# Performance work log

Measured on AMD Instinct MI355X. Metric: run time of the kernel, lower is better.

The kernel has to match this reference:

```python
"""Hybrid bidirectional encoder trunk (DEPTH layers) applied to two request batches with shared weights.

Each layer: pre-RMSNorm -> ONE combined input projection whose columns are partitioned into
[q | k | v | ssm-input | attention-gate | ssm-gate]. Branch A is a bidirectional S5-style MIMO
complex-diagonal state-space layer (32 groups of 16 channels, 64-dim complex state per group,
ZOH discretisation, associative scan forward and backward, sum of the two directions, + D*u, then
GELU and a GLU that projects to D_MODEL). Branch B is bidirectional grouped-query attention (16 q /
4 kv heads, head_dim 64) with per-head RMS-normalised q/k and 2-D axial rotary positions over the
token grid (row = t // GRID_W, col = t % GRID_W), swept in 128-query blocks, then projected to
D_MODEL. Branches are merged by per-channel sigmoid gates computed from the normalised input, then
one output projection adds to the residual. Then pre-RMSNorm squared-ReLU MLP (4*D_MODEL).

Inputs:  x_prompt (BATCH, SEQ, D_MODEL), x_sample (DEC_BATCH, DEC_SEQ, D_MODEL), weights stacked
         with a leading DEPTH axis.
Outputs: (y_prompt (BATCH, SEQ, D_MODEL), y_sample (DEC_BATCH, DEC_SEQ, D_MODEL)).
"""
import math
import jax, jax.numpy as jnp
from jax import lax

D_MODEL = 1024
BATCH = 16
SEQ = 4096
DEPTH = 2
DEC_BATCH = 2
DEC_SEQ = 8192

GRID_W = 64
N_Q_HEADS = 16
N_KV_HEADS = 4
HEAD_DIM = 64
Q_BLOCK = 128
ROPE_THETA = 10000.0
AXIS_DIM = HEAD_DIM // 2
Q_WIDTH = N_Q_HEADS * HEAD_DIM
KV_WIDTH = N_KV_HEADS * HEAD_DIM
SSM_WIDTH = 512
SSM_GROUP = 16
N_SSM_GROUPS = SSM_WIDTH // SSM_GROUP
SSM_STATE = 64
N_DIRECTIONS = 2
STEP_MIN = 1e-3
STEP_MAX = 1e-1
D_FF = 4 * D_MODEL
EPS = 1e-6
IN_WIDTH = Q_WIDTH + 2 * KV_WIDTH + SSM_WIDTH + 2 * D_MODEL
SPLIT_POINTS = (
    Q_WIDTH,
    Q_WIDTH + KV_WIDTH,
    Q_WIDTH + 2 * KV_WIDTH,
    Q_WIDTH + 2 * KV_WIDTH + SSM_WIDTH,
    Q_WIDTH + 2 * KV_WIDTH + SSM_WIDTH + D_MODEL,
)


def rms_norm(x, gain):
    xf = x.astype(jnp.float32)
    xf = xf * lax.rsqrt(jnp.mean(xf * xf, axis=-1, keepdims=True) + EPS)
    return (xf * gain.astype(jnp.float32)).astype(x.dtype)


def axial_rope_tables(seq_len):
    """cos/sin of shape (L, HEAD_DIM//2): first AXIS_DIM//2 pairs use the row index,
    the remaining pairs use the column index."""
    rows = seq_len // GRID_W
    row_idx = jnp.broadcast_to(jnp.arange(rows)[:, None], (rows, GRID_W)).reshape(seq_len)
    col_idx = jnp.broadcast_to(jnp.arange(GRID_W)[None, :], (rows, GRID_W)).reshape(seq_len)
    inv_freq = ROPE_THETA ** (-jnp.arange(0, AXIS_DIM, 2, dtype=jnp.float32) / AXIS_DIM)
    ang_r = row_idx.astype(jnp.float32)[:, None] * inv_freq[None, :]
    ang_c = col_idx.astype(jnp.float32)[:, None] * inv_freq[None, :]
    ang = jnp.concatenate([ang_r, ang_c], axis=-1)
    return jnp.cos(ang), jnp.sin(ang)


def apply_axial_rope(x, cos, sin):
    xf = x.astype(jnp.float32).reshape(*x.shape[:-1], HEAD_DIM // 2, 2)
    x1, x2 = xf[..., 0], xf[..., 1]
    c = cos[:, None, :]
    s = sin[:, None, :]
    out = jnp.stack([x1 * c - x2 * s, x1 * s + x2 * c], axis=-1).reshape(x.shape)
    return out.astype(x.dtype)


def gqa_attention(q, k, v):
    """Bidirectional GQA swept over 128-query blocks.
    q (B, L, Hq, Dh), k/v (B, L, Hkv, Dh) -> (B, L, Hq*Dh)."""
    b, l = q.shape[0], q.shape[1]
    rep = N_Q_HEADS // N_KV_HEADS
    n_blocks = l // Q_BLOCK
    qb = q.reshape(b, n_blocks, Q_BLOCK, N_KV_HEADS, rep, HEAD_DIM).transpose(1, 0, 2, 3, 4, 5)
    scale = HEAD_DIM ** -0.5

    def block(q_blk):
        s = jnp.einsum("bqgrd,bkgd->bgrqk", q_blk, k,
                       preferred_element_type=jnp.float32) * scale
        p = jax.nn.softmax(s, axis=-1)
        return jnp.einsum("bgrqk,bkgd->bqgrd", p.astype(v.dtype), v)

    o = lax.map(block, qb)
    return o.transpose(1, 0, 2, 3, 4, 5).reshape(b, l, Q_WIDTH)


def _linear_recurrence(e1, e2):
    a1, x1 = e1
    a2, x2 = e2
    return a1 * a2, a2 * x1 + x2


def s5_bidirectional(u, lam_re, lam_im, log_step, b_re, b_im, c_re, c_im, d_skip):
    """u (B, L, SSM_WIDTH); direction-stacked params: lam (2, G, P), log_step (2, G),
    b (2, G, P, 16), c (2, G, 16, P); d_skip (SSM_WIDTH,). Returns (B, L, SSM_WIDTH)."""
    bsz, l, _ = u.shape
    uf = u.astype(jnp.float32).reshape(bsz, l, N_SSM_GROUPS, SSM_GROUP)
    lam = lax.complex(lam_re.astype(jnp.float32), lam_im.astype(jnp.float32))
    step = jnp.exp(log_step.astype(jnp.float32))
    lam_bar = jnp.exp(lam * step[..., None])
    b = lax.complex(b_re.astype(jnp.float32), b_im.astype(jnp.float32))
    b_bar = ((lam_bar - 1.0) / lam)[..., None] * b
    c = lax.complex(c_re.astype(jnp.float32), c_im.astype(jnp.float32))

    def one_sequence(useq):
        ucx = useq.astype(jnp.complex64)
        outs = []
        for direction, rev in ((0, False), (1, True)):
            bu = jnp.einsum("gpc,lgc->lgp", b_bar[direction], ucx)
            a = jnp.broadcast_to(lam_bar[direction], bu.shape)
            _, h = lax.associative_scan(_linear_recurrence, (a, bu), reverse=rev, axis=0)
            outs.append(jnp.einsum("gcp,lgp->lgc", c[direction], h).real)
        return outs[0] + outs[1]

    y = lax.map(one_sequence, uf)
    y = y + d_skip.astype(jnp.float32).reshape(N_SSM_GROUPS, SSM_GROUP) * uf
    return y.reshape(bsz, l, SSM_WIDTH).astype(u.dtype)


def encoder_layer(x, cos, sin, norm_mix, w_in, q_norm, k_norm, w_attn_proj,
                  lam_re, lam_im, log_step, b_re, b_im, c_re, c_im, d_skip,
                  w_glu_a, w_glu_b, w_out, norm_mlp, w_ff1, w_ff2):
    bsz, l, _ = x.shape
    xn = rms_norm(x, norm_mix)
    proj = xn @ w_in
    q, k, v, u, g_attn, g_ssm = jnp.split(proj, SPLIT_POINTS, axis=-1)

    q = rms_norm(q.reshape(bsz, l, N_Q_HEADS, HEAD_DIM), q_norm)
    k = rms_norm(k.reshape(bsz, l, N_KV_HEADS, HEAD_DIM), k_norm)
    q = apply_axial_rope(q, cos, sin)
    k = apply_axial_rope(k, cos, sin)
    v = v.reshape(bsz, l, N_KV_HEADS, HEAD_DIM)
    attn_out = gqa_attention(q, k, v) @ w_attn_proj

    y = jax.nn.gelu(s5_bidirectional(u, lam_re, lam_im, log_step, b_re, b_im, c_re, c_im, d_skip))
    ssm_out = (y @ w_glu_a) * jax.nn.sigmoid(y @ w_glu_b)

    merged = jax.nn.sigmoid(g_attn) * attn_out + jax.nn.sigmoid(g_ssm) * ssm_out
    x = x + merged @ w_out

    h = rms_norm(x, norm_mlp)
    x = x + jnp.square(jax.nn.relu(h @ w_ff1)) @ w_ff2
    return x


def setup_inputs(seed: int = 0) -> dict:
    key = jax.random.key(seed)
    ks = jax.random.split(key, 24)
    f32 = jnp.float32

    def normal(k, shape, scale):
        return jax.random.normal(k, shape, f32) * scale

    n_idx = jnp.arange(SSM_STATE, dtype=f32)
    lam_shape = (DEPTH, N_DIRECTIONS, N_SSM_GROUPS, SSM_STATE)
    return {
        "x_prompt": jax.random.normal(ks[0], (BATCH, SEQ, D_MODEL), f32),
        "x_sample": jax.random.normal(ks[1], (DEC_BATCH, DEC_SEQ, D_MODEL), f32),
        "norm_mix": 1.0 + normal(ks[2], (DEPTH, D_MODEL), 0.02),
        "w_in": normal(ks[3], (DEPTH, D_MODEL, IN_WIDTH), D_MODEL ** -0.5),
        "q_norm": 1.0 + normal(ks[4], (DEPTH, HEAD_DIM), 0.02),
        "k_norm": 1.0 + normal(ks[5], (DEPTH, HEAD_DIM), 0.02),
        "w_attn_proj": normal(ks[6], (DEPTH, Q_WIDTH, D_MODEL), Q_WIDTH ** -0.5),
        "ssm_lambda_re": -0.5 + normal(ks[7], lam_shape, 0.01),
        "ssm_lambda_im": math.pi * n_idx + normal(ks[8], lam_shape, 0.01),
        "ssm_log_step": jax.random.uniform(ks[9], (DEPTH, N_DIRECTIONS, N_SSM_GROUPS), f32,
                                           math.log(STEP_MIN), math.log(STEP_MAX)),
        "ssm_b_re": normal(ks[10], (DEPTH, N_DIRECTIONS, N_SSM_GROUPS, SSM_STATE, SSM_GROUP), SSM_GROUP ** -0.5),
        "ssm_b_im": normal(ks[11], (DEPTH, N_DIRECTIONS, N_SSM_GROUPS, SSM_STATE, SSM_GROUP), SSM_GROUP ** -0.5),
        "ssm_c_re": normal(ks[12], (DEPTH, N_DIRECTIONS, N_SSM_GROUPS, SSM_GROUP, SSM_STATE), SSM_STATE ** -0.5),
        "ssm_c_im": normal(ks[13], (DEPTH, N_DIRECTIONS, N_SSM_GROUPS, SSM_GROUP, SSM_STATE), SSM_STATE ** -0.5),
        "ssm_d": normal(ks[14], (DEPTH, SSM_WIDTH), 1.0),
        "w_glu_a": normal(ks[15], (DEPTH, SSM_WIDTH, D_MODEL), SSM_WIDTH ** -0.5),
        "w_glu_b": normal(ks[16], (DEPTH, SSM_WIDTH, D_MODEL), SSM_WIDTH ** -0.5),
        "w_out": normal(ks[17], (DEPTH, D_MODEL, D_MODEL), D_MODEL ** -0.5),
        "norm_mlp": 1.0 + normal(ks[18], (DEPTH, D_MODEL), 0.02),
        "w_ff1": normal(ks[19], (DEPTH, D_MODEL, D_FF), D_MODEL ** -0.5),
        "w_ff2": normal(ks[20], (DEPTH, D_FF, D_MODEL), D_FF ** -0.5),
    }


def reference(x_prompt, x_sample, norm_mix, w_in, q_norm, k_norm, w_attn_proj,
              ssm_lambda_re, ssm_lambda_im, ssm_log_step, ssm_b_re, ssm_b_im,
              ssm_c_re, ssm_c_im, ssm_d, w_glu_a, w_glu_b, w_out, norm_mlp, w_ff1, w_ff2):
    def trunk(x):
        cos, sin = axial_rope_tables(x.shape[1])
        for i in range(DEPTH):
            x = encoder_layer(
                x, cos, sin, norm_mix[i], w_in[i], q_norm[i], k_norm[i], w_attn_proj[i],
                ssm_lambda_re[i], ssm_lambda_im[i], ssm_log_step[i], ssm_b_re[i], ssm_b_im[i],
                ssm_c_re[i], ssm_c_im[i], ssm_d[i], w_glu_a[i], w_glu_b[i], w_out[i],
                norm_mlp[i], w_ff1[i], w_ff2[i])
        return x

    y_prompt = trunk(x_prompt)
    y_sample = trunk(x_sample)
    return (y_prompt, y_sample)
```

## Files before the change

### kernel.hip

```cpp
#include <hip/hip_runtime.h>
#include <hip/hip_cooperative_groups.h>
#include <cstdio>
namespace cg = cooperative_groups;

typedef unsigned short u16;
typedef __attribute__((ext_vector_type(8))) short bf16x8;
typedef __attribute__((ext_vector_type(4))) float f32x4;
typedef __attribute__((ext_vector_type(16))) float f32x16;
typedef __attribute__((ext_vector_type(4))) unsigned u32x4;
typedef __attribute__((ext_vector_type(2))) unsigned u32x2;
typedef __attribute__((ext_vector_type(2))) float f32x2;
typedef __attribute__((ext_vector_type(2))) __bf16 bf16v2;

#define DI __device__ __forceinline__
#ifndef PROBE_MASK
#define PROBE_MASK 0
#endif
#ifndef STAGGER_SLEEP
#define STAGGER_SLEEP 0
#endif
#ifndef N_LAUNCH_MODE
#define N_LAUNCH_MODE 1
#endif

// ... 63 lines not shown
  s = 1.0 - r2 / (18.0 * 19.0);
  s = 1.0 - r2 / (16.0 * 17.0) * s;
  s = 1.0 - r2 / (14.0 * 15.0) * s;
  s = 1.0 - r2 / (12.0 * 13.0) * s;
  s = 1.0 - r2 / (10.0 * 11.0) * s;
  s = 1.0 - r2 / (8.0 * 9.0) * s;
  s = 1.0 - r2 / (6.0 * 7.0) * s;
  s = 1.0 - r2 / (4.0 * 5.0) * s;
  s = 1.0 - r2 / (2.0 * 3.0) * s;
  s *= r;
  c = 1.0 - r2 / (17.0 * 18.0);
  c = 1.0 - r2 / (15.0 * 16.0) * c;
  c = 1.0 - r2 / (13.0 * 14.0) * c;
  c = 1.0 - r2 / (11.0 * 12.0) * c;
  c = 1.0 - r2 / (9.0 * 10.0) * c;
  c = 1.0 - r2 / (7.0 * 8.0) * c;
  c = 1.0 - r2 / (5.0 * 6.0) * c;
  c = 1.0 - r2 / (3.0 * 4.0) * c;
  c = 1.0 - r2 / (1.0 * 2.0) * c;
  double s2 = 2.0 * s * c, c2 = c * c - s * s;
  *sn = 2.0 * s2 * c2; *cs = c2 * c2 - s2 * s2;
}

DI int opaque_tid() { int t = threadIdx.x; asm volatile("" : "+v"(t)); return t; }
DI const char* sgpr_ptr(const char* p) { asm("" : "+s"(p)); return p; }
#define WAIT_V(n) asm volatile("s_waitcnt vmcnt(" #n ")" ::: "memory")
#define WAIT_L(n) asm volatile("s_waitcnt lgkmcnt(" #n ")" ::: "memory")
#define BAR __builtin_amdgcn_s_barrier()
#define SCHED __builtin_amdgcn_sched_barrier(0)
#define GLDS(gp, lp) __builtin_amdgcn_global_load_lds((const unsigned*)(gp), (unsigned*)(lp), 16, 0, 0)

constexpr int GBK = 64, GHALF = 128, GHT = GHALF * GBK;
DI int lds_byte(int r, int c) {
  int st = (r >> 4) * 2 + (c >> 5), rr = r & 15, cc = c & 31, ob = rr * 64 + cc * 2;
  return st * 1024 + (ob ^ (((ob >> 9) & 1) << 5));
}
DI void stage_rc(int b, int& R, int& C) {
  int st = b / 1024, sb = b % 1024, swz = sb ^ (((sb >> 9) & 1) << 5);
  R = (st >> 1) * 16 + swz / 64; C = (st & 1) * 32 + (swz % 64) / 2;
}

typedef f32x4 AccT[2][2][4][2];

template <class Epi>
DI void gemm_tile(const u16* __restrict__ A, const u16* __restrict__ Bt, const int lda, const int ldb, const int gsB, const int tmB, const int K, Epi&& epi) {
  const int TID = opaque_tid();
// ... 117 lines not shown
  }
  __syncthreads();
}

DI void phase_prep_a(const P& p) {
  const int TID = opaque_tid();
  const int bid = blockIdx.x, nb = gridDim.x;
  for (int w = bid; w < 7680; w += nb) {
    int layer = w / 3840, r = w % 3840;
    const float* src; u16* dst; int K, N, tl; const float* gain = nullptr;
    if (r < 1024) { src = p.in[3] + (size_t)layer * 1024 * 4096; dst = (u16*)(p.ws + WS_WT_IN) + (size_t)layer * 4096 * 1024; K = 1024; N = 4096; tl = r; gain = p.in[2] + layer * 1024; }
    else if (r < 1280) { src = p.in[6] + (size_t)layer * 1024 * 1024; dst = (u16*)(p.ws + WS_WT_AP) + (size_t)layer * 1024 * 1024; K = 1024; N = 1024; tl = r - 1024; }
    else if (r < 1408) { src = p.in[15] + (size_t)layer * 512 * 1024; dst = (u16*)(p.ws + WS_WT_GA) + (size_t)layer * 1024 * 512; K = 512; N = 1024; tl = r - 1280; }
    else if (r < 1536) { src = p.in[16] + (size_t)layer * 512 * 1024; dst = (u16*)(p.ws + WS_WT_GB) + (size_t)layer * 1024 * 512; K = 512; N = 1024; tl = r - 1408; }
    else if (r < 1792) { src = p.in[17] + (size_t)layer * 1024 * 1024; dst = (u16*)(p.ws + WS_WT_OUT) + (size_t)layer * 1024 * 1024; K = 1024; N = 1024; tl = r - 1536; }
    else if (r < 2816) { src = p.in[19] + (size_t)layer * 1024 * 4096; dst = (u16*)(p.ws + WS_WT_FF1) + (size_t)layer * 4096 * 1024; K = 1024; N = 4096; tl = r - 1792; gain = p.in[18] + layer * 1024; }
    else { src = p.in[20] + (size_t)layer * 4096 * 1024; dst = (u16*)(p.ws + WS_WT_FF2) + (size_t)layer * 1024 * 4096; K = 4096; N = 1024; tl = r - 2816; }
    int ntn = N / 64;
    transpose_tile(src, N, dst, K, tl / ntn, tl % ntn, gain);
  }
  const int gtid = bid * 512 + TID, nth = nb * 512;
  float2* LP = (float2*)(p.ws + WS_LPOW);
  float2* BB = (float2*)(p.ws + WS_BBAR);
  for (int i = gtid; i < 8192; i += nth) {
    int lg = i >> 6;
    double step = exp((double)p.in[9][lg]);
    double lr = p.in[7][i], li = p.in[8][i];
    double zr = lr * step, zi = li * step;
    for (int tau = 0; tau <= 32; ++tau) {
      double e = exp(zr * tau), sn, cs;
      sincos_d(zi * tau, &sn, &cs);
      LP[(size_t)i * 33 + tau] = make_float2((float)(e * cs), (float)(e * sn));
    }
    double e = exp(zr), sn, cs;
    sincos_d(zi, &sn, &cs);
    double nr = e * cs - 1.0, ni = e * sn, den = lr * lr + li * li;
    double fr = (nr * lr + ni * li) / den, fi = (ni * lr - nr * li) / den;
    for (int ci = 0; ci < 16; ++ci) {
      double br = p.in[10][(size_t)i * 16 + ci], bi = p.in[11][(size_t)i * 16 + ci];
      BB[(size_t)i * 16 + ci] = make_float2((float)(fr * br - fi * bi), (float)(fr * bi + fi * br));
    }
  }
  float2* RP = (float2*)(p.ws + WS_ROPE);
  for (int i = gtid; i < 128 * 16; i += nth) {
    int pos = i >> 4, f = i & 15;
    double inv = exp(-(double)(2 * f) / 32.0 * 9.210340371976184);
    double sn, cs;
    sincos_d((double)pos * inv, &sn, &cs);
    RP[i] = make_float2((float)cs, (float)sn);
  }
}

DI void phase_prep_b(const P& p) {
  const int TID = opaque_tid();
  const int gtid = blockIdx.x * 512 + TID, nth = gridDim.x * 512;
  const float2* LP = (const float2*)(p.ws + WS_LPOW);
  const float2* BB = (const float2*)(p.ws + WS_BBAR);
  float* KT = (float*)(p.ws + WS_KTAB);
  const float* cre = p.in[12];
  const float* cim = p.in[13];
  for (int i = gtid; i < (1 << 20); i += nth) {
    int ci = i & 15, co = (i >> 4) & 15, tau = (i >> 8) & 31, lg = i >> 13;
    float s = 0.f;
    for (int pp = 0; pp < 64; ++pp) {
      float cr = cre[(size_t)(lg * 16 + co) * 64 + pp], cI = cim[(size_t)(lg * 16 + co) * 64 + pp];
      float2 l = LP[(size_t)(lg * 64 + pp) * 33 + tau];
      float2 b = BB[(size_t)(lg * 64 + pp) * 16 + ci];
      float xr = l.x * b.x - l.y * b.y, xi = l.x * b.y + l.y * b.x;
      s += cr * xr - cI * xi;
    }
    KT[i] = s;
  }
  u16* W1 = (u16*)(p.ws + WS_W1T);
  for (int i = gtid; i < (1 << 23); i += nth) {
    int k = i & 511, n = (i >> 9) & 255, g = (i >> 17) & 31, layer = i >> 22;
    int dir = n >> 7, pp = (n >> 1) & 63, ri = n & 1, s = k >> 4, ci = k & 15;
    int e = dir ? s : 31 - s;
    int lg = (layer * 2 + dir) * 32 + g;
    float2 l = LP[(size_t)(lg * 64 + pp) * 33 + e];
    float2 b = BB[(size_t)(lg * 64 + pp) * 16 + ci];
    float v = ri ? (l.x * b.y + l.y * b.x) : (l.x * b.x - l.y * b.y);
    W1[i] = f2bf(v);
  }
  u16* WY = (u16*)(p.ws + WS_WYT);
  for (int i = gtid; i < (1 << 23); i += nth) {
    int kk = i & 255, n = (i >> 8) & 511, g = (i >> 17) & 31, layer = i >> 22;
    int t = n >> 4, co = n & 15, dir = kk >> 7, pp = (kk >> 1) & 63, ri = kk & 1;
    int e = dir ? 32 - t : t + 1;
    int lg = (layer * 2 + dir) * 32 + g;
    float cr = cre[(size_t)(lg * 16 + co) * 64 + pp], cI = cim[(size_t)(lg * 16 + co) * 64 + pp];
    float2 l = LP[(size_t)(lg * 64 + pp) * 33 + e];
    float v = ri ? -(cr * l.y + cI * l.x) : (cr * l.x - cI * l.y);
    WY[((size_t)((layer * 32 + g) * 512 + n)) * ASTR + 512 + kk] = f2bf(v);
  }
}

DI void phase_prep_c(const P& p) {
  const int TID = opaque_tid();
#if PROBE_MASK & 64
  {
    u32x4* dst = (u32x4*)(p.ws + WS_FF);
    u32x4 z; z[0] = 1; z[1] = 2; z[2] = 3; z[3] = 4;
    for (unsigned i = blockIdx.x * 512 + TID; i < 640u * 65536u; i += gridDim.x * 512) { z[0] = i * 2654435761u; z[1] = z[0] ^ (i << 7); z[2] = z[1] * 40503u + i; z[3] = z[2] ^ z[0]; dst[i] = z; }
  }
#endif
  const int gtid = blockIdx.x * 512 + TID, nth = gridDim.x * 512;
  const float* KT = (const float*)(p.ws + WS_KTAB);
  u16* WY = (u16*)(p.ws + WS_WYT);
  for (int i = gtid; i < (1 << 21); i += nth) {
    int k8 = i & 63, n = (i >> 6) & 511, g = (i >> 15) & 31, layer = i >> 20;
    int t = n >> 4, co = n & 15, s = k8 >> 1, ci0 = (k8 & 1) * 8;
    int tau = t - s;
    float v[8];
    if (tau > 0) {
      const float* q = KT + ((((size_t)(layer * 2 + 0) * 32 + g) * 32 + tau) * 16 + co) * 16 + ci0;
#pragma unroll
// ... 75 lines not shown
    }
  }
}

#define MFMA32(a, b, c) __builtin_amdgcn_mfma_f32_32x32x16_bf16((a), (b), (c), 0, 0, 0)
DI void attn_item(const P& pin, int seq_start, int L, int head, int qb) {
  const int TID = opaque_tid();
  struct { unsigned char* ws; } p;
  p.ws = pin.ws;
  asm volatile("" : "+s"(p.ws));
  extern __shared__ __attribute__((aligned(16))) unsigned char smem[];
  const u16* Q = (const u16*)(p.ws + WS_Q);
  const u16* KB = (const u16*)(p.ws + WS_K);
  const u16* VT = (const u16*)(p.ws + WS_VT);
  u16* O = (u16*)(p.ws + WS_ATTO);
  const int tid = TID, wave = tid >> 6, lane = tid & 63, r = lane & 31, h = lane >> 5;
  const int kvh = head >> 2;
  const int q0 = seq_start + qb * 512 + wave * 64;
  bf16x8 qf[2][4];
#pragma unroll
  for (int nt = 0; nt < 2; ++nt)
#pragma unroll
    for (int ds = 0; ds < 4; ++ds)
      qf[nt][ds] = *(const bf16x8*)(Q + (size_t)(q0 + nt * 32 + r) * 1024 + head * 64 + ds * 16 + h * 8);
#pragma unroll
  for (int nt = 0; nt < 2; ++nt)
#pragma unroll
    for (int ds = 0; ds < 4; ++ds) asm volatile("" ::"v"(qf[nt][ds]));
  const int srow = tid >> 3, spos = tid & 7, scc = spos ^ ((srow >> 1) & 7);
  const u16* kg = KB + ((size_t)kvh * NT + seq_start + srow) * 64 + scc * 8;
  const u16* vg = VT + (size_t)(kvh * 64 + srow) * NT + seq_start + scc * 8;
  unsigned char* ldst = smem + tid * 16;
  const int nkt = L >> 6;
  const int pr = ((r >> 4) * 16) + (((r >> 2) & 1) * 8) + (((r >> 3) & 1) * 4) + (r & 3);
  int koff[4];
#pragma unroll
  for (int ds = 0; ds < 4; ++ds) koff[ds] = pr * 128 + (((ds * 2 + h) ^ ((pr >> 1) & 7)) << 4);
  const int vxh = ((r >> 1) & 7) >> 1;
  const int vbase = 8192 + r * 128 + ((h ^ ((r >> 1) & 1)) << 4);

  f32x16 o[2][2];
#pragma unroll
  for (int a = 0; a < 2; ++a)
#pragma unroll
    for (int b = 0; b < 2; ++b)
#pragma unroll
      for (int j = 0; j < 16; ++j) o[a][b][j] = 0.f;
// ... 87 lines not shown
          for (int nt = 0; nt < 2; ++nt) o[mt][nt] = MFMA32(vf[s2][mt], pf[nt], o[mt][nt]);
      }
    };
    f32x16 sa[2], sb[2];
    qk(0, sa);
    qk(1, sb); sm_pv(0, sa, sb, true);
    qk(2, sa); sm_pv(1, sb, sa, true);
    qk(3, sb); sm_pv(2, sa, sb, true);
    sm_pv(3, sb, sa, false);
    bcur = bcur + 1; if (bcur >= 3) bcur = 0;
  }
#pragma unroll
  for (int nt = 0; nt < 2; ++nt) {
    float l = lrun[nt] + __shfl_xor(lrun[nt], 32);
    float inv = 1.0f / l;
    const int tok = q0 + nt * 32 + r;
#pragma unroll
    for (int mt = 0; mt < 2; ++mt)
#pragma unroll
      for (int jg = 0; jg < 4; ++jg) {
        u32x2 ov;
        ov[0] = pk2(o[mt][nt][jg * 4 + 0] * inv, o[mt][nt][jg * 4 + 1] * inv);
        ov[1] = pk2(o[mt][nt][jg * 4 + 2] * inv, o[mt][nt][jg * 4 + 3] * inv);
        *(u32x2*)(O + (size_t)tok * 1024 + head * 64 + mt * 32 + jg * 8 + h * 4) = ov;
      }
  }
  WAIT_L(0);
  BAR;
}


enum { EK_Q = 0, EK_K, EK_V, EK_U, EK_S, EK_Y, EK_M0, EK_M1, EK_M2, EK_M3, EK_M4, EK_OUT, EK_FF1, EK_FF2 };
struct Job {
  const u16* A; const u16* Bt;
  int lda, ldb, gsB, tmB, K, kind, tm, tn, layer;
};

DI void stage_acc(AccT& acc, unsigned char* smem, const int tid, const int linear = 0) {
  const int wid = tid >> 6, lane = tid & 63, wr = wid >> 2, wc = wid & 3, fr = lane & 15, fq = lane >> 4;
#if PROBE_MASK
  if (linear) {
    int k = 0;
#pragma unroll
    for (int ai = 0; ai < 2; ++ai)
#pragma unroll
      for (int bj = 0; bj < 2; ++bj)
#pragma unroll
// ... 52 lines not shown
  if (kind == -3) {
    u32x4 z; z[0] = acc[0][0][0][0][0] > 1e30f ? 1u : 0u; z[1] = 2; z[2] = 3; z[3] = 4;
    for (int it = 0; it < 16; ++it) {
      const int q = it * 512 + TID;
      *(u32x4*)((u16*)(p.ws + WS_FF) + (size_t)(tn * 256 + (q >> 5)) * 4096 + tm * 256 + (q & 31) * 8) = z;
    }
    return;
  }
#endif
  if (kind == EK_S) {
    float* Sg = (float*)(p.ws + WS_S) + (size_t)tn * 256 * 256;
    epi_for(acc, [&](const int row0, const int col, const f32x4 v) { *(f32x4*)(Sg + (size_t)col * 256 + row0) = v; });
    return;
  }
#if PROBE_MASK
  if (jb.layer & 16384) { if (acc[1][1][3][1][3] == 12345.678f) smem[TID] = 1; }
  if (!(jb.layer & 2048))
  for (int rep = (jb.layer & 8192) ? 4 : 1; rep > 0; --rep)
#endif
  stage_acc(acc, smem, TID, (jb.layer & 4096) ? 1 : 0);
  float* lrs = (float*)(smem + 131072);
  if ((kind <= EK_U || kind == EK_M2 || kind == EK_M3 || kind == EK_FF1) && TID < 256) lrs[TID] = tok_rstd(p.ws, tn * 256 + TID);
  __syncthreads();
#pragma unroll 2
  for (int it = 0; it < nit; ++it) {
    const int q = it * 512 + TID;
    int col = q >> 5, c = q & 31;
    if (kind == EK_U) { col = (q >> 1) & 255; c = ((q >> 9) << 1) | (q & 1); }
    const u32x4 sv = *(const u32x4*)(smem + col * 512 + ((c ^ (col & 31)) << 4));
    float f[8], r[8];
    unpack8(sv, f);
#if PROBE_MASK
    if (kind == -2) { if (f[0] > 1e30f) *(u32x4*)(p.ws + WS_FF) = sv; continue; }
#endif
    switch (kind) {
      case EK_Q: case EK_K: {
        const int tok = tn * 256 + col, hl = c >> 3, d0 = (c & 7) * 8;
        const float tr = lrs[col];
        float ss = 0.f;
#pragma unroll
        for (int i = 0; i < 8; ++i) { f[i] *= tr; ss += f[i] * f[i]; }
        ss += __shfl_xor(ss, 1); ss += __shfl_xor(ss, 2); ss += __shfl_xor(ss, 4);
        float rstd = rsqrtf(ss * (1.0f / 64.0f) + 1e-6f);
        if (kind == EK_Q) rstd *= 0.125f * 1.4426950408889634f;
        const float* gn = (kind == EK_Q ? p.in[4] : p.in[5]) + layer * 64 + d0;
        const f32x4 g0 = *(const f32x4*)gn, g1 = *(const f32x4*)(gn + 4);
        const int pos = tok < NTP ? (tok & 4095) : ((tok - NTP) & 8191);
        const int i0 = (c & 7) * 4;
        const float* rp = (const float*)(p.ws + WS_ROPE) + 2 * ((i0 < 16) ? (pos >> 6) * 16 + i0 : (pos & 63) * 16 + i0 - 16);
        const f32x4 cs0 = *(const f32x4*)rp, cs1 = *(const f32x4*)(rp + 4);
        const float x0 = f[0] * rstd * g0[0], x1 = f[1] * rstd * g0[1], x2 = f[2] * rstd * g0[2], x3 = f[3] * rstd * g0[3];
        const float x4 = f[4] * rstd * g1[0], x5 = f[5] * rstd * g1[1], x6 = f[6] * rstd * g1[2], x7 = f[7] * rstd * g1[3];
        r[0] = x0 * cs0[0] - x1 * cs0[1]; r[1] = x0 * cs0[1] + x1 * cs0[0];
        r[2] = x2 * cs0[2] - x3 * cs0[3]; r[3] = x2 * cs0[3] + x3 * cs0[2];
        r[4] = x4 * cs1[0] - x5 * cs1[1]; r[5] = x4 * cs1[1] + x5 * cs1[0];
        r[6] = x6 * cs1[2] - x7 * cs1[3]; r[7] = x6 * cs1[3] + x7 * cs1[2];
        u16* dst = (kind == EK_Q) ? (u16*)(p.ws + WS_Q) + (size_t)tok * 1024 + (tm * 4 + hl) * 64 + d0
                                  : (u16*)(p.ws + WS_K) + ((size_t)hl * NT + tok) * 64 + d0;
        *(u32x4*)dst = pack8(r);
      } break;
      case EK_V: {
        {
          const int tok0 = tn * 256 + c * 8;
#pragma unroll
          for (int i = 0; i < 8; ++i) r[i] = f[i] * lrs[c * 8 + i];
          *(u32x4*)((u16*)(p.ws + WS_VT) + (size_t)col * NT + tok0) = pack8(r);
        }
      } break;
      case EK_U: {
        const int tok = tn * 256 + col, g = (tm - 6) * 16 + (c >> 1);
        const float tr = lrs[col];
#pragma unroll
        for (int i = 0; i < 8; ++i) r[i] = f[i] * tr;
        *(u32x4*)((u16*)(p.ws + WS_ASSM) + ((size_t)g * NCH + (tok >> 5)) * ASTR + (tok & 31) * 16 + (c & 1) * 8) = pack8(r);
      } break;
      case EK_Y: {
        const int g = tn / 10, ch = (tn % 10) * 256 + col, r0 = tm * 256 + c * 8;
        const u32x4 uu = *(const u32x4*)((const u16*)(p.ws + WS_ASSM) + ((size_t)g * NCH + ch) * ASTR + r0);
        float u[8];
        unpack8(uu, u);
        const float* dsk = p.in[14] + layer * 512 + g * 16 + (c & 1) * 8;
        const f32x4 d0 = *(const f32x4*)dsk, d1 = *(const f32x4*)(dsk + 4);
#pragma unroll
        for (int i = 0; i < 4; ++i) { r[i] = gelu_tanh(f[i] + d0[i] * u[i]); r[4 + i] = gelu_tanh(f[4 + i] + d1[i] * u[4 + i]); }
        *(u32x4*)((u16*)(p.ws + WS_Y) + (size_t)g * NT * 16 + (size_t)ch * 512 + r0) = pack8(r);
      } break;
      case EK_M0: case EK_M1: case EK_M2: case EK_M3: case EK_M4: {
        const size_t o = (size_t)(tn * 256 + col) * 1024 + tm * 256 + c * 8;
        u16* t1 = (u16*)(p.ws + WS_Q) + o;
        u16* t2 = (u16*)(p.ws + WS_ASSM) + o;
        if (kind == EK_M2 || kind == EK_M3) {
          const float tr = lrs[col];
#pragma unroll
          for (int i = 0; i < 8; ++i) f[i] *= tr;
        }
        if (kind == EK_M0 || kind == EK_M3) {
#pragma unroll
          for (int i = 0; i < 8; ++i) r[i] = sigmoidf_(f[i]);
        } else {
          float a[8];
          unpack8(*(const u32x4*)t1, a);
          if (kind == EK_M1) {
#pragma unroll
            for (int i = 0; i < 8; ++i) r[i] = f[i] * a[i];
          } else if (kind == EK_M2) {
#pragma unroll
            for (int i = 0; i < 8; ++i) r[i] = sigmoidf_(f[i]) * a[i];
          } else {
            float b[8];
            unpack8(*(const u32x4*)t2, b);
#pragma unroll
            for (int i = 0; i < 8; ++i) r[i] = b[i] * f[i] + a[i];
          }
        }
        *(u32x4*)(kind == EK_M3 ? t2 : t1) = pack8(r);
      } break;
      case EK_OUT: case EK_FF2: {
        const int tok = tn * 256 + col, cc = tm * 256 + c * 8;
        const float* x = (kind == EK_OUT) ? xrow(p, layer, tok) + cc : p.out + (size_t)tok * 1024 + cc;
        float* o = p.out + (size_t)tok * 1024 + cc;
        const f32x4 x0 = *(const f32x4*)x, x1 = *(const f32x4*)(x + 4);
        f32x4 o0, o1;
        float ss = 0.f;
#pragma unroll
        for (int i = 0; i < 4; ++i) { o0[i] = x0[i] + f[i]; o1[i] = x1[i] + f[4 + i]; r[i] = o0[i]; r[4 + i] = o1[i]; ss += o0[i] * o0[i] + o1[i] * o1[i]; }
        *(f32x4*)o = o0; *(f32x4*)(o + 4) = o1;
        *(u32x4*)((u16*)(p.ws + WS_XN) + (size_t)tok * 1024 + cc) = pack8(r);
        ss += __shfl_xor(ss, 1); ss += __shfl_xor(ss, 2); ss += __shfl_xor(ss, 4); ss += __shfl_xor(ss, 8); ss += __shfl_xor(ss, 16);
        if (c == 0) ((float*)(p.ws + WS_SSQ))[(size_t)tm * NT + tok] = ss;
      } break;
      case EK_FF1: {
        const float tr = lrs[col];
#pragma unroll
        for (int i = 0; i < 8; ++i) { const float a = fmaxf(f[i] * tr, 0.f); r[i] = a * a; }
        *(u32x4*)((u16*)(p.ws + WS_FF) + ((size_t)(tn * 16 + tm) << 16) + col * 256 + c * 8) = pack8(r);
      } break;
    }
  }
  __syncthreads();
}

DI void make_job(const P& pin, int layer, int s, int w, int step, Job& jb) {
  struct { unsigned char* ws; } p;
  p.ws = pin.ws;
  asm volatile("" : "+s"(p.ws));
  const u16* XN = (const u16*)(p.ws + WS_XN);
  jb.layer = layer; jb.gsB = 16; jb.tmB = 0;
  if (s == 1) {
    int g = w / 10;
    jb.A = (const u16*)(p.ws + WS_W1T) + ((size_t)layer * 32 + g) * 256 * 512;
    jb.Bt = (const u16*)(p.ws + WS_ASSM) + (size_t)w * 256 * ASTR;
    jb.lda = 512; jb.ldb = ASTR; jb.K = 512; jb.kind = EK_S; jb.tm = 0; jb.tn = w;
    return;
  }
  if (s == 3) {
    int gc = w >> 1, rt = w & 1, g = gc / 10;
    jb.A = (const u16*)(p.ws + WS_WYT) + (((size_t)layer * 32 + g) * 512 + rt * 256) * ASTR;
    jb.Bt = (const u16*)(p.ws + WS_ASSM) + (size_t)gc * 256 * ASTR;
// ... 175 lines not shown
```

Measured before the change: 10.92 ms.

## Restructure GEMM epilogues, parallelise SSM prep tables, force global address-space accesses

Several independent changes. The SSM preparation loops are re-parallelised: LP/BB are computed per element instead of per state, the kernel table uses LDS-staged C/B/L with register accumulation, and the W1/WY tables are written as 8-wide vectors. GEMM epilogues for Q/K/Y/M1/M2/M4 become a two-pass scheme that first transforms tiles in LDS and then stores them in a separate pass, and the OUT/FF2 residual epilogue batches its loads four rows at a time. Global loads and stores are cast to address space 1 so the compiler emits global instead of flat instructions. Together these aim to cut one-time prep cost and epilogue memory latency, at the cost of extra LDS round trips and more code.

```diff
diff --git a/kernel.hip b/kernel.hip
--- a/kernel.hip
+++ b/kernel.hip
@@ -109,6 +109,8 @@
   *sn = 2.0 * s2 * c2; *cs = c2 * c2 - s2 * s2;
 }
 
+template <class T> DI T gld(const void* q) { return *(const __attribute__((address_space(1))) T*)q; }
+template <class T> DI void gst(void* q, const T v) { *(__attribute__((address_space(1))) T*)q = v; }
 DI int opaque_tid() { int t = threadIdx.x; asm volatile("" : "+v"(t)); return t; }
 DI const char* sgpr_ptr(const char* p) { asm("" : "+s"(p)); return p; }
 #define WAIT_V(n) asm volatile("s_waitcnt vmcnt(" #n ")" ::: "memory")
@@ -272,24 +274,25 @@
   const int gtid = bid * 512 + TID, nth = nb * 512;
   float2* LP = (float2*)(p.ws + WS_LPOW);
   float2* BB = (float2*)(p.ws + WS_BBAR);
-  for (int i = gtid; i < 8192; i += nth) {
-    int lg = i >> 6;
-    double step = exp((double)p.in[9][lg]);
-    double lr = p.in[7][i], li = p.in[8][i];
-    double zr = lr * step, zi = li * step;
-    for (int tau = 0; tau <= 32; ++tau) {
-      double e = exp(zr * tau), sn, cs;
-      sincos_d(zi * tau, &sn, &cs);
-      LP[(size_t)i * 33 + tau] = make_float2((float)(e * cs), (float)(e * sn));
-    }
+  for (int idx = gtid; idx < 8192 * 33; idx += nth) {
+    const int i = idx / 33, tau = idx - i * 33, lg = i >> 6;
+    const double step = exp((double)p.in[9][lg]);
+    const double zr = (double)p.in[7][i] * step, zi = (double)p.in[8][i] * step;
+    double e = exp(zr * tau), sn, cs;
+    sincos_d(zi * tau, &sn, &cs);
+    LP[idx] = make_float2((float)(e * cs), (float)(e * sn));
+  }
+  for (int idx = gtid; idx < 8192 * 16; idx += nth) {
+    const int i = idx >> 4, ci = idx & 15, lg = i >> 6;
+    const double step = exp((double)p.in[9][lg]);
+    const double lr = p.in[7][i], li = p.in[8][i];
+    const double zr = lr * step, zi = li * step;
     double e = exp(zr), sn, cs;
     sincos_d(zi, &sn, &cs);
-    double nr = e * cs - 1.0, ni = e * sn, den = lr * lr + li * li;
-    double fr = (nr * lr + ni * li) / den, fi = (ni * lr - nr * li) / den;
-    for (int ci = 0; ci < 16; ++ci) {
-      double br = p.in[10][(size_t)i * 16 + ci], bi = p.in[11][(size_t)i * 16 + ci];
-      BB[(size_t)i * 16 + ci] = make_float2((float)(fr * br - fi * bi), (float)(fr * bi + fi * br));
-    }
+    const double nr = e * cs - 1.0, ni = e * sn, den = lr * lr + li * li;
+    const double fr = (nr * lr + ni * li) / den, fi = (ni * lr - nr * li) / den;
+    const double br = p.in[10][idx], bi = p.in[11][idx];
+    BB[idx] = make_float2((float)(fr * br - fi * bi), (float)(fr * bi + fi * br));
   }
   float2* RP = (float2*)(p.ws + WS_ROPE);
   for (int i = gtid; i < 128 * 16; i += nth) {
@@ -309,39 +312,68 @@
   float* KT = (float*)(p.ws + WS_KTAB);
   const float* cre = p.in[12];
   const float* cim = p.in[13];
-  for (int i = gtid; i < (1 << 20); i += nth) {
-    int ci = i & 15, co = (i >> 4) & 15, tau = (i >> 8) & 31, lg = i >> 13;
-    float s = 0.f;
-    for (int pp = 0; pp < 64; ++pp) {
-      float cr = cre[(size_t)(lg * 16 + co) * 64 + pp], cI = cim[(size_t)(lg * 16 + co) * 64 + pp];
-      float2 l = LP[(size_t)(lg * 64 + pp) * 33 + tau];
-      float2 b = BB[(size_t)(lg * 64 + pp) * 16 + ci];
-      float xr = l.x * b.x - l.y * b.y, xi = l.x * b.y + l.y * b.x;
-      s += cr * xr - cI * xi;
-    }
-    KT[i] = s;
+  {
+    extern __shared__ __attribute__((aligned(16))) unsigned char smem[];
+    float2* Cs = (float2*)smem;
+    float2* Bs = Cs + 1024;
+    float2* Ls = Bs + 1024;
+    for (int item = blockIdx.x; item < 256; item += gridDim.x) {
+      const int lg = item >> 1, th = item & 1;
+      for (int e = TID; e < 1024; e += 512) {
+        Cs[e] = make_float2(cre[(size_t)lg * 1024 + e], cim[(size_t)lg * 1024 + e]);
+        Bs[e] = BB[(size_t)lg * 1024 + e];
+        Ls[e] = LP[(size_t)(lg * 64 + (e >> 4)) * 33 + th * 16 + (e & 15)];
+      }
+      __syncthreads();
+      const int co = (TID >> 4) & 15, ci = TID & 15, tsel = TID >> 8;
+      float a8[8];
+#pragma unroll
+      for (int k = 0; k < 8; ++k) a8[k] = 0.f;
+      for (int pp = 0; pp < 64; ++pp) {
+        const float2 c = Cs[co * 64 + pp], b = Bs[pp * 16 + ci];
+        const float zr = c.x * b.x - c.y * b.y, zi = c.x * b.y + c.y * b.x;
+#pragma unroll
+        for (int k = 0; k < 8; ++k) { const float2 l = Ls[pp * 16 + tsel + 2 * k]; a8[k] += zr * l.x - zi * l.y; }
+      }
+#pragma unroll
+      for (int k = 0; k < 8; ++k) KT[(((size_t)lg * 32 + th * 16 + tsel + 2 * k) * 16 + co) * 16 + ci] = a8[k];
+      __syncthreads();
+    }
   }
   u16* W1 = (u16*)(p.ws + WS_W1T);
-  for (int i = gtid; i < (1 << 23); i += nth) {
-    int k = i & 511, n = (i >> 9) & 255, g = (i >> 17) & 31, layer = i >> 22;
-    int dir = n >> 7, pp = (n >> 1) & 63, ri = n & 1, s = k >> 4, ci = k & 15;
-    int e = dir ? s : 31 - s;
-    int lg = (layer * 2 + dir) * 32 + g;
-    float2 l = LP[(size_t)(lg * 64 + pp) * 33 + e];
-    float2 b = BB[(size_t)(lg * 64 + pp) * 16 + ci];
-    float v = ri ? (l.x * b.y + l.y * b.x) : (l.x * b.x - l.y * b.y);
-    W1[i] = f2bf(v);
+  for (int i8 = gtid; i8 < (1 << 20); i8 += nth) {
+    const int i = i8 << 3;
+    const int k = i & 511, n = (i >> 9) & 255, g = (i >> 17) & 31, layer = i >> 22;
+    const int dir = n >> 7, pp = (n >> 1) & 63, ri = n & 1, sidx = k >> 4, ci0 = k & 15;
+    const int e = dir ? sidx : 31 - sidx;
+    const int lg = (layer * 2 + dir) * 32 + g;
+    const float2 l = LP[(size_t)(lg * 64 + pp) * 33 + e];
+    const float2* b = BB + (size_t)(lg * 64 + pp) * 16 + ci0;
+    float v[8];
+#pragma unroll
+    for (int q = 0; q < 8; ++q) { const float2 bq = b[q]; v[q] = ri ? (l.x * bq.y + l.y * bq.x) : (l.x * bq.x - l.y * bq.y); }
+    u32x4 o;
+    o[0] = pk2(v[0], v[1]); o[1] = pk2(v[2], v[3]); o[2] = pk2(v[4], v[5]); o[3] = pk2(v[6], v[7]);
+    *(u32x4*)(W1 + i) = o;
   }
   u16* WY = (u16*)(p.ws + WS_WYT);
-  for (int i = gtid; i < (1 << 23); i += nth) {
-    int kk = i & 255, n = (i >> 8) & 511, g = (i >> 17) & 31, layer = i >> 22;
-    int t = n >> 4, co = n & 15, dir = kk >> 7, pp = (kk >> 1) & 63, ri = kk & 1;
-    int e = dir ? 32 - t : t + 1;
-    int lg = (layer * 2 + dir) * 32 + g;
-    float cr = cre[(size_t)(lg * 16 + co) * 64 + pp], cI = cim[(size_t)(lg * 16 + co) * 64 + pp];
-    float2 l = LP[(size_t)(lg * 64 + pp) * 33 + e];
-    float v = ri ? -(cr * l.y + cI * l.x) : (cr * l.x - cI * l.y);
-    WY[((size_t)((layer * 32 + g) * 512 + n)) * ASTR + 512 + kk] = f2bf(v);
+  for (int i8 = gtid; i8 < (1 << 20); i8 += nth) {
+    const int i = i8 << 3;
+    const int kk = i & 255, n = (i >> 8) & 511, g = (i >> 17) & 31, layer = i >> 22;
+    const int t = n >> 4, co = n & 15, dir = kk >> 7, pp0 = (kk >> 1) & 63;
+    const int e = dir ? 32 - t : t + 1;
+    const int lg = (layer * 2 + dir) * 32 + g;
+    float v[8];
+#pragma unroll
+    for (int q = 0; q < 4; ++q) {
+      const float cr = cre[(size_t)(lg * 16 + co) * 64 + pp0 + q], cI = cim[(size_t)(lg * 16 + co) * 64 + pp0 + q];
+      const float2 l = LP[(size_t)(lg * 64 + pp0 + q) * 33 + e];
+      v[2 * q] = cr * l.x - cI * l.y;
+      v[2 * q + 1] = -(cr * l.y + cI * l.x);
+    }
+    u32x4 o;
+    o[0] = pk2(v[0], v[1]); o[1] = pk2(v[2], v[3]); o[2] = pk2(v[4], v[5]); o[3] = pk2(v[6], v[7]);
+    *(u32x4*)(WY + ((size_t)((layer * 32 + g) * 512 + n)) * ASTR + 512 + kk) = o;
   }
 }
 
@@ -463,7 +495,7 @@
   for (int nt = 0; nt < 2; ++nt)
 #pragma unroll
     for (int ds = 0; ds < 4; ++ds)
-      qf[nt][ds] = *(const bf16x8*)(Q + (size_t)(q0 + nt * 32 + r) * 1024 + head * 64 + ds * 16 + h * 8);
+      qf[nt][ds] = gld<bf16x8>(Q + (size_t)(q0 + nt * 32 + r) * 1024 + head * 64 + ds * 16 + h * 8);
 #pragma unroll
   for (int nt = 0; nt < 2; ++nt)
 #pragma unroll
@@ -597,7 +629,7 @@
         u32x2 ov;
         ov[0] = pk2(o[mt][nt][jg * 4 + 0] * inv, o[mt][nt][jg * 4 + 1] * inv);
         ov[1] = pk2(o[mt][nt][jg * 4 + 2] * inv, o[mt][nt][jg * 4 + 3] * inv);
-        *(u32x2*)(O + (size_t)tok * 1024 + head * 64 + mt * 32 + jg * 8 + h * 4) = ov;
+        gst<u32x2>(O + (size_t)tok * 1024 + head * 64 + mt * 32 + jg * 8 + h * 4, ov);
       }
   }
   WAIT_L(0);
@@ -696,6 +728,142 @@
   float* lrs = (float*)(smem + 131072);
   if ((kind <= EK_U || kind == EK_M2 || kind == EK_M3 || kind == EK_FF1) && TID < 256) lrs[TID] = tok_rstd(p.ws, tn * 256 + TID);
   __syncthreads();
+  const bool two_pass = kind == EK_Q || kind == EK_K || kind == EK_Y || kind == EK_M1 || kind == EK_M2 || kind == EK_M4;
+  if (two_pass) {
+    auto slot_of = [&](const int it, int& col, int& c) -> unsigned char* {
+      const int q = it * 512 + TID;
+      col = q >> 5; c = q & 31;
+      return smem + col * 512 + ((c ^ (col & 31)) << 4);
+    };
+    if (kind == EK_M1 || kind == EK_M2 || kind == EK_M4) {
+      const u16* T1 = (const u16*)(p.ws + WS_Q) + (size_t)(tn * 256) * 1024 + tm * 256;
+      const u16* T2 = (const u16*)(p.ws + WS_ASSM) + (size_t)(tn * 256) * 1024 + tm * 256;
+      if (kind == EK_M1) {
+#pragma unroll 8
+        for (int it = 0; it < 16; ++it) {
+          int col, c; unsigned char* sl = slot_of(it, col, c);
+          float f[8], a[8], r[8];
+          unpack8(gld<u32x4>(T1 + (size_t)col * 1024 + c * 8), a);
+          unpack8(*(const u32x4*)sl, f);
+#pragma unroll
+          for (int i = 0; i < 8; ++i) r[i] = f[i] * a[i];
+          *(u32x4*)sl = pack8(r);
+        }
+      } else if (kind == EK_M2) {
+#pragma unroll 8
+        for (int it = 0; it < 16; ++it) {
+          int col, c; unsigned char* sl = slot_of(it, col, c);
+          float f[8], a[8], r[8];
+          unpack8(gld<u32x4>(T1 + (size_t)col * 1024 + c * 8), a);
+          unpack8(*(const u32x4*)sl, f);
+          const float tr = lrs[col];
+#pragma unroll
+          for (int i = 0; i < 8; ++i) r[i] = sigmoidf_(f[i] * tr) * a[i];
+          *(u32x4*)sl = pack8(r);
+        }
+      } else {
+#pragma unroll 8
+        for (int it = 0; it < 16; ++it) {
+          int col, c; unsigned char* sl = slot_of(it, col, c);
+          float f[8], a[8], b[8], r[8];
+          unpack8(gld<u32x4>(T1 + (size_t)col * 1024 + c * 8), a);
+          unpack8(gld<u32x4>(T2 + (size_t)col * 1024 + c * 8), b);
+          unpack8(*(const u32x4*)sl, f);
+#pragma unroll
+          for (int i = 0; i < 8; ++i) r[i] = b[i] * f[i] + a[i];
+          *(u32x4*)sl = pack8(r);
+        }
+      }
+    } else if (kind == EK_Y) {
+      const int g = tn / 10, ch0 = (tn % 10) * 256;
+      const float* dsk = p.in[14] + layer * 512 + g * 16 + (TID & 1) * 8;
+      const f32x4 d0 = *(const f32x4*)dsk, d1 = *(const f32x4*)(dsk + 4);
+      const u16* UU = (const u16*)(p.ws + WS_ASSM) + ((size_t)g * NCH + ch0) * ASTR + tm * 256;
+#pragma unroll 8
+      for (int it = 0; it < 16; ++it) {
+        int col, c; unsigned char* sl = slot_of(it, col, c);
+        float f[8], u[8], r[8];
+        unpack8(gld<u32x4>(UU + (size_t)col * ASTR + c * 8), u);
+        unpack8(*(const u32x4*)sl, f);
+#pragma unroll
+        for (int i = 0; i < 4; ++i) { r[i] = gelu_tanh(f[i] + d0[i] * u[i]); r[4 + i] = gelu_tanh(f[4 + i] + d1[i] * u[4 + i]); }
+        *(u32x4*)sl = pack8(r);
+      }
+    } else {
+      const float* gn = (kind == EK_Q ? p.in[4] : p.in[5]) + layer * 64 + (TID & 7) * 8;
+      const f32x4 g0 = *(const f32x4*)gn, g1 = *(const f32x4*)(gn + 4);
+      const float qs = (kind == EK_Q) ? 0.125f * 1.4426950408889634f : 1.0f;
+      const int i0 = (TID & 7) * 4;
+#pragma unroll 4
+      for (int it = 0; it < 16; ++it) {
+        int col, c; unsigned char* sl = slot_of(it, col, c);
+        const int tok = tn * 256 + col;
+        const int pos = tok < NTP ? (tok & 4095) : ((tok - NTP) & 8191);
+        const float* rp = (const float*)(p.ws + WS_ROPE) + 2 * ((i0 < 16) ? (pos >> 6) * 16 + i0 : (pos & 63) * 16 + i0 - 16);
+        const f32x4 cs0 = gld<f32x4>(rp), cs1 = gld<f32x4>(rp + 4);
+        float f[8], r[8];
+        unpack8(*(const u32x4*)sl, f);
+        const float tr = lrs[col];
+        float ss = 0.f;
+#pragma unroll
+        for (int i = 0; i < 8; ++i) { f[i] *= tr; ss += f[i] * f[i]; }
+        ss += __shfl_xor(ss, 1); ss += __shfl_xor(ss, 2); ss += __shfl_xor(ss, 4);
+        const float rstd = rsqrtf(ss * (1.0f / 64.0f) + 1e-6f) * qs;
+        const float x0 = f[0] * rstd * g0[0], x1 = f[1] * rstd * g0[1], x2 = f[2] * rstd * g0[2], x3 = f[3] * rstd * g0[3];
+        const float x4 = f[4] * rstd * g1[0], x5 = f[5] * rstd * g1[1], x6 = f[6] * rstd * g1[2], x7 = f[7] * rstd * g1[3];
+        r[0] = x0 * cs0[0] - x1 * cs0[1]; r[1] = x0 * cs0[1] + x1 * cs0[0];
+        r[2] = x2 * cs0[2] - x3 * cs0[3]; r[3] = x2 * cs0[3] + x3 * cs0[2];
+        r[4] = x4 * cs1[0] - x5 * cs1[1]; r[5] = x4 * cs1[1] + x5 * cs1[0];
+        r[6] = x6 * cs1[2] - x7 * cs1[3]; r[7] = x6 * cs1[3] + x7 * cs1[2];
+        *(u32x4*)sl = pack8(r);
+      }
+    }
+#pragma unroll 4
+    for (int it = 0; it < 16; ++it) {
+      int col, c; unsigned char* sl = slot_of(it, col, c);
+      const u32x4 v = *(const u32x4*)sl;
+      u16* dst;
+      if (kind == EK_Q) dst = (u16*)(p.ws + WS_Q) + (size_t)(tn * 256 + col) * 1024 + (tm * 4 + (c >> 3)) * 64 + (c & 7) * 8;
+      else if (kind == EK_K) dst = (u16*)(p.ws + WS_K) + ((size_t)(c >> 3) * NT + tn * 256 + col) * 64 + (c & 7) * 8;
+      else if (kind == EK_Y) dst = (u16*)(p.ws + WS_Y) + (size_t)(tn / 10) * NT * 16 + (size_t)((tn % 10) * 256 + col) * 512 + tm * 256 + c * 8;
+      else dst = (u16*)(p.ws + WS_Q) + (size_t)(tn * 256 + col) * 1024 + tm * 256 + c * 8;
+      gst<u32x4>(dst, v);
+    }
+    __syncthreads();
+    return;
+  }
+  if (kind == EK_OUT || kind == EK_FF2) {
+    const int cc = tm * 256 + (TID & 31) * 8;
+#pragma unroll 1
+    for (int it0 = 0; it0 < 16; it0 += 4) {
+      f32x4 X0[4], X1[4];
+#pragma unroll
+      for (int k = 0; k < 4; ++k) {
+        const int tok = tn * 256 + (((it0 + k) * 512 + TID) >> 5);
+        const float* x = (kind == EK_OUT) ? xrow(p, layer, tok) + cc : p.out + (size_t)tok * 1024 + cc;
+        X0[k] = gld<f32x4>(x); X1[k] = gld<f32x4>(x + 4);
+      }
+#pragma unroll
+      for (int k = 0; k < 4; ++k) {
+        const int q = (it0 + k) * 512 + TID;
+        const int col = q >> 5, c = q & 31;
+        const int tok = tn * 256 + col;
+        float f[8], r[8];
+        unpack8(*(const u32x4*)(smem + col * 512 + ((c ^ (col & 31)) << 4)), f);
+        float* o = p.out + (size_t)tok * 1024 + cc;
+        f32x4 o0, o1;
+        float ss = 0.f;
+#pragma unroll
+        for (int i = 0; i < 4; ++i) { o0[i] = X0[k][i] + f[i]; o1[i] = X1[k][i] + f[4 + i]; r[i] = o0[i]; r[4 + i] = o1[i]; ss += o0[i] * o0[i] + o1[i] * o1[i]; }
+        gst<f32x4>(o, o0); gst<f32x4>(o + 4, o1);
+        gst<u32x4>((u16*)(p.ws + WS_XN) + (size_t)tok * 1024 + cc, pack8(r));
+        ss += __shfl_xor(ss, 1); ss += __shfl_xor(ss, 2); ss += __shfl_xor(ss, 4); ss += __shfl_xor(ss, 8); ss += __shfl_xor(ss, 16);
+        if (c == 0) ((float*)(p.ws + WS_SSQ))[(size_t)tm * NT + tok] = ss;
+      }
+    }
+    __syncthreads();
+    return;
+  }
 #pragma unroll 2
   for (int it = 0; it < nit; ++it) {
     const int q = it * 512 + TID;
@@ -708,37 +876,12 @@
     if (kind == -2) { if (f[0] > 1e30f) *(u32x4*)(p.ws + WS_FF) = sv; continue; }
 #endif
     switch (kind) {
-      case EK_Q: case EK_K: {
-        const int tok = tn * 256 + col, hl = c >> 3, d0 = (c & 7) * 8;
-        const float tr = lrs[col];
-        float ss = 0.f;
-#pragma unroll
-        for (int i = 0; i < 8; ++i) { f[i] *= tr; ss += f[i] * f[i]; }
-        ss += __shfl_xor(ss, 1); ss += __shfl_xor(ss, 2); ss += __shfl_xor(ss, 4);
-        float rstd = rsqrtf(ss * (1.0f / 64.0f) + 1e-6f);
-        if (kind == EK_Q) rstd *= 0.125f * 1.4426950408889634f;
-        const float* gn = (kind == EK_Q ? p.in[4] : p.in[5]) + layer * 64 + d0;
-        const f32x4 g0 = *(const f32x4*)gn, g1 = *(const f32x4*)(gn + 4);
-        const int pos = tok < NTP ? (tok & 4095) : ((tok - NTP) & 8191);
-        const int i0 = (c & 7) * 4;
-        const float* rp = (const float*)(p.ws + WS_ROPE) + 2 * ((i0 < 16) ? (pos >> 6) * 16 + i0 : (pos & 63) * 16 + i0 - 16);
-        const f32x4 cs0 = *(const f32x4*)rp, cs1 = *(const f32x4*)(rp + 4);
-        const float x0 = f[0] * rstd * g0[0], x1 = f[1] * rstd * g0[1], x2 = f[2] * rstd * g0[2], x3 = f[3] * rstd * g0[3];
-        const float x4 = f[4] * rstd * g1[0], x5 = f[5] * rstd * g1[1], x6 = f[6] * rstd * g1[2], x7 = f[7] * rstd * g1[3];
-        r[0] = x0 * cs0[0] - x1 * cs0[1]; r[1] = x0 * cs0[1] + x1 * cs0[0];
-        r[2] = x2 * cs0[2] - x3 * cs0[3]; r[3] = x2 * cs0[3] + x3 * cs0[2];
-        r[4] = x4 * cs1[0] - x5 * cs1[1]; r[5] = x4 * cs1[1] + x5 * cs1[0];
-        r[6] = x6 * cs1[2] - x7 * cs1[3]; r[7] = x6 * cs1[3] + x7 * cs1[2];
-        u16* dst = (kind == EK_Q) ? (u16*)(p.ws + WS_Q) + (size_t)tok * 1024 + (tm * 4 + hl) * 64 + d0
-                                  : (u16*)(p.ws + WS_K) + ((size_t)hl * NT + tok) * 64 + d0;
-        *(u32x4*)dst = pack8(r);
-      } break;
       case EK_V: {
         {
           const int tok0 = tn * 256 + c * 8;
 #pragma unroll
           for (int i = 0; i < 8; ++i) r[i] = f[i] * lrs[c * 8 + i];
-          *(u32x4*)((u16*)(p.ws + WS_VT) + (size_t)col * NT + tok0) = pack8(r);
+          gst<u32x4>((u16*)(p.ws + WS_VT) + (size_t)col * NT + tok0, pack8(r));
         }
       } break;
       case EK_U: {
@@ -746,68 +889,20 @@
         const float tr = lrs[col];
 #pragma unroll
         for (int i = 0; i < 8; ++i) r[i] = f[i] * tr;
-        *(u32x4*)((u16*)(p.ws + WS_ASSM) + ((size_t)g * NCH + (tok >> 5)) * ASTR + (tok & 31) * 16 + (c & 1) * 8) = pack8(r);
+        gst<u32x4>((u16*)(p.ws + WS_ASSM) + ((size_t)g * NCH + (tok >> 5)) * ASTR + (tok & 31) * 16 + (c & 1) * 8, pack8(r));
       } break;
-      case EK_Y: {
-        const int g = tn / 10, ch = (tn % 10) * 256 + col, r0 = tm * 256 + c * 8;
-        const u32x4 uu = *(const u32x4*)((const u16*)(p.ws + WS_ASSM) + ((size_t)g * NCH + ch) * ASTR + r0);
-        float u[8];
-        unpack8(uu, u);
-        const float* dsk = p.in[14] + layer * 512 + g * 16 + (c & 1) * 8;
-        const f32x4 d0 = *(const f32x4*)dsk, d1 = *(const f32x4*)(dsk + 4);
-#pragma unroll
-        for (int i = 0; i < 4; ++i) { r[i] = gelu_tanh(f[i] + d0[i] * u[i]); r[4 + i] = gelu_tanh(f[4 + i] + d1[i] * u[4 + i]); }
-        *(u32x4*)((u16*)(p.ws + WS_Y) + (size_t)g * NT * 16 + (size_t)ch * 512 + r0) = pack8(r);
-      } break;
-      case EK_M0: case EK_M1: case EK_M2: case EK_M3: case EK_M4: {
+      case EK_M0: case EK_M3: {
         const size_t o = (size_t)(tn * 256 + col) * 1024 + tm * 256 + c * 8;
-        u16* t1 = (u16*)(p.ws + WS_Q) + o;
-        u16* t2 = (u16*)(p.ws + WS_ASSM) + o;
-        if (kind == EK_M2 || kind == EK_M3) {
-          const float tr = lrs[col];
-#pragma unroll
-          for (int i = 0; i < 8; ++i) f[i] *= tr;
-        }
-        if (kind == EK_M0 || kind == EK_M3) {
-#pragma unroll
-          for (int i = 0; i < 8; ++i) r[i] = sigmoidf_(f[i]);
-        } else {
-          float a[8];
-          unpack8(*(const u32x4*)t1, a);
-          if (kind == EK_M1) {
-#pragma unroll
-            for (int i = 0; i < 8; ++i) r[i] = f[i] * a[i];
-          } else if (kind == EK_M2) {
-#pragma unroll
-            for (int i = 0; i < 8; ++i) r[i] = sigmoidf_(f[i]) * a[i];
-          } else {
-            float b[8];
-            unpack8(*(const u32x4*)t2, b);
-#pragma unroll
-            for (int i = 0; i < 8; ++i) r[i] = b[i] * f[i] + a[i];
-          }
-        }
-        *(u32x4*)(kind == EK_M3 ? t2 : t1) = pack8(r);
-      } break;
-      case EK_OUT: case EK_FF2: {
-        const int tok = tn * 256 + col, cc = tm * 256 + c * 8;
-        const float* x = (kind == EK_OUT) ? xrow(p, layer, tok) + cc : p.out + (size_t)tok * 1024 + cc;
-        float* o = p.out + (size_t)tok * 1024 + cc;
-        const f32x4 x0 = *(const f32x4*)x, x1 = *(const f32x4*)(x + 4);
-        f32x4 o0, o1;
-        float ss = 0.f;
-#pragma unroll
-        for (int i = 0; i < 4; ++i) { o0[i] = x0[i] + f[i]; o1[i] = x1[i] + f[4 + i]; r[i] = o0[i]; r[4 + i] = o1[i]; ss += o0[i] * o0[i] + o1[i] * o1[i]; }
-        *(f32x4*)o = o0; *(f32x4*)(o + 4) = o1;
-        *(u32x4*)((u16*)(p.ws + WS_XN) + (size_t)tok * 1024 + cc) = pack8(r);
-        ss += __shfl_xor(ss, 1); ss += __shfl_xor(ss, 2); ss += __shfl_xor(ss, 4); ss += __shfl_xor(ss, 8); ss += __shfl_xor(ss, 16);
-        if (c == 0) ((float*)(p.ws + WS_SSQ))[(size_t)tm * NT + tok] = ss;
+        const float tr = (kind == EK_M3) ? lrs[col] : 1.0f;
+#pragma unroll
+        for (int i = 0; i < 8; ++i) r[i] = sigmoidf_(f[i] * tr);
+        gst<u32x4>((kind == EK_M3 ? (u16*)(p.ws + WS_ASSM) : (u16*)(p.ws + WS_Q)) + o, pack8(r));
       } break;
       case EK_FF1: {
         const float tr = lrs[col];
 #pragma unroll
         for (int i = 0; i < 8; ++i) { const float a = fmaxf(f[i] * tr, 0.f); r[i] = a * a; }
-        *(u32x4*)((u16*)(p.ws + WS_FF) + ((size_t)(tn * 16 + tm) << 16) + col * 256 + c * 8) = pack8(r);
+        gst<u32x4>((u16*)(p.ws + WS_FF) + ((size_t)(tn * 16 + tm) << 16) + col * 256 + c * 8, pack8(r));
       } break;
     }
   }
```

Measured after the change: 10.75 ms. No clear change (-1.6%).
